# Kernel tuning notes

Measured on AMD Instinct MI355X. Metric: run time of the kernel, lower is better.

The kernel has to match this reference:

```python
import jax, jax.numpy as jnp
from jax import lax

D_MODEL = 1024
BATCH = 2
SEQ = 16384
DEPTH = 1

R_HEADS = 8
R_HEAD_DIM = 64
R_WIDTH = R_HEADS * R_HEAD_DIM
DECAY_LORA = 64
ICLR_LORA = 64
GATE_LORA = 160
LNX_EPS = 64e-5
R_COLS = 3 * R_WIDTH + DECAY_LORA + ICLR_LORA + GATE_LORA
N_Q_HEADS = 8
N_KV_HEADS = 2
GQA = N_Q_HEADS // N_KV_HEADS
HEAD_DIM = 64
N_WIDTH = N_Q_HEADS * HEAD_DIM
KV_WIDTH = N_KV_HEADS * HEAD_DIM
N_COLS = N_WIDTH + 6 * KV_WIDTH + 3 * N_Q_HEADS
CMP_BLOCK = 32
CMP_STRIDE = 16
CMP_HIDDEN = 256
SEL_BLOCK = 64
SEL_TOPK = 16
WINDOW = 512
Q_BLOCK = 128
ROPE_THETA = 500000.0
ROT_DIM = HEAD_DIM // 4
IN_COLS = R_COLS + N_COLS
MIX_WIDTH = R_WIDTH + N_WIDTH
D_FF = ((8 * D_MODEL + 3 * 256 - 1) // (3 * 256)) * 256
NORM_EPS = 1e-6
MASK = -1e30
FORCE = 1e6


def rms_norm(x, g):
    xf = x.astype(jnp.float32)
    y = xf * lax.rsqrt(jnp.mean(xf * xf, axis=-1, keepdims=True) + NORM_EPS)
    return (y * g.astype(jnp.float32)).astype(x.dtype)


def partial_rope(x, pos):
    half = ROT_DIM // 2
    inv_freq = jnp.power(jnp.float32(ROPE_THETA), -jnp.arange(half, dtype=jnp.float32) * 2.0 / ROT_DIM)
    ang = pos.astype(jnp.float32)[..., None] * inv_freq
    cos = jnp.cos(ang)[:, :, None, :]
    sin = jnp.sin(ang)[:, :, None, :]
    xf = x.astype(jnp.float32)
    x1 = xf[..., :half]
    x2 = xf[..., half:ROT_DIM]
    out = jnp.concatenate([x1 * cos - x2 * sin, x2 * cos + x1 * sin, xf[..., ROT_DIM:]], axis=-1)
    return out.astype(x.dtype)


def rwkv7_group(cols, mu_shift, w0, w2, a0, a2, g2, k_k, k_a, r_k, lnx_w, lnx_b):
    B, S, _ = cols.shape
    f32 = jnp.float32
    prev = jnp.pad(cols, ((0, 0), (1, 0), (0, 0)))[:, :-1]
    cols = cols + (prev - cols) * mu_shift
    o = 0
    r = cols[..., o:o + R_WIDTH]; o += R_WIDTH
    k = cols[..., o:o + R_WIDTH]; o += R_WIDTH
    v = cols[..., o:o + R_WIDTH]; o += R_WIDTH
    w_lat = cols[..., o:o + DECAY_LORA]; o += DECAY_LORA
    a_lat = cols[..., o:o + ICLR_LORA]; o += ICLR_LORA
    g_lat = cols[..., o:o + GATE_LORA]

    w = -jax.nn.softplus(-(w0 + jnp.tanh(w_lat) @ w2).astype(f32)) - 0.5
    decay = jnp.exp(-jnp.exp(w))
    a = jax.nn.sigmoid((a0 + a_lat @ a2).astype(f32))
    g = jax.nn.sigmoid(g_lat) @ g2
    kk = (k * k_k).astype(f32)
    k_mod = k.astype(f32) * (1.0 + (a - 1.0) * k_a.astype(f32))

    heads = lambda t: t.astype(f32).reshape(B, S, R_HEADS, R_HEAD_DIM)
    kk = heads(kk)
    kk = kk / jnp.maximum(jnp.sqrt(jnp.sum(kk * kk, axis=-1, keepdims=True)), 1e-12)
    rh, kh, vh, ah, wh = heads(r), heads(k_mod), heads(v), heads(a), heads(decay)

    def step(state, inp):
        r_t, w_t, k_t, v_t, an_t, b_t = inp
        sa = jnp.einsum('bhvk,bhk->bhv', state, an_t)
        state = state * w_t[:, :, None, :] + sa[..., None] * b_t[:, :, None, :] + v_t[..., None] * k_t[:, :, None, :]
        return state, jnp.einsum('bhvk,bhk->bhv', state, r_t)

    seq_first = lambda t: jnp.moveaxis(t, 1, 0)
    state0 = jnp.zeros((B, R_HEADS, R_HEAD_DIM, R_HEAD_DIM), f32)
    xs = (seq_first(rh), seq_first(wh), seq_first(kh), seq_first(vh), seq_first(-kk), seq_first(kk * ah))
    _, y = lax.scan(step, state0, xs)
    y = jnp.moveaxis(y, 0, 1)

    mean = jnp.mean(y, axis=-1, keepdims=True)
    var = jnp.mean(jnp.square(y - mean), axis=-1, keepdims=True)
    y = ((y - mean) * lax.rsqrt(var + LNX_EPS)).reshape(B, S, R_WIDTH) * lnx_w + lnx_b
    bonus = jnp.sum(rh * kh * r_k.astype(f32), axis=-1, keepdims=True) * vh
    y = (y + bonus.reshape(B, S, R_WIDTH)) * g
    return y.astype(cols.dtype)


def compress(t, pe, w1, b1, w2):
    B, Hk, S, D = t.shape
    n_blk = S // CMP_STRIDE
    n_sub = CMP_BLOCK // CMP_STRIDE
    n_cmp = n_blk - n_sub + 1
    blocks = t.reshape(B, Hk, n_blk, CMP_STRIDE, D)
    win = jnp.concatenate([blocks[:, :, i:i + n_cmp] for i in range(n_sub)], axis=3)
    win = (win + pe).reshape(B, Hk, n_cmp, CMP_BLOCK * D)
    return jax.nn.silu(win @ w1 + b1) @ w2


def nsa_group(cols, positions, pe_k, wk1, bk1, wk2, pe_v, wv1, bv1, wv2):
    B, S, _ = cols.shape
    f32 = jnp.float32
    scale = HEAD_DIM ** -0.5
    q = partial_rope(cols[..., :N_WIDTH].reshape(B, S, N_Q_HEADS, HEAD_DIM), positions)
    q = q.reshape(B, S, N_KV_HEADS, GQA, HEAD_DIM).transpose(0, 2, 3, 1, 4)

    def kv(i, rope):
        o = N_WIDTH + i * KV_WIDTH
        t = cols[..., o:o + KV_WIDTH].reshape(B, S, N_KV_HEADS, HEAD_DIM)
        if rope:
            t = partial_rope(t, positions)
        return t.transpose(0, 2, 1, 3)

    k_cmp, v_cmp = kv(0, False), kv(1, False)
    k_slc, v_slc = kv(2, True), kv(3, True)
    k_win, v_win = kv(4, True), kv(5, True)
    gates = jax.nn.sigmoid(cols[..., N_WIDTH + 6 * KV_WIDTH:].reshape(B, S, N_KV_HEADS, GQA, 3))
    gates = gates.transpose(0, 2, 3, 1, 4)

    kc = compress(k_cmp, pe_k, wk1, bk1, wk2)
    vc = compress(v_cmp, pe_v, wv1, bv1, wv2)
    n_cmp = kc.shape[2]
    pos_c = positions[:, CMP_BLOCK - 1::CMP_STRIDE][:, :n_cmp]
    kc = partial_rope(kc.transpose(0, 2, 1, 3), pos_c).transpose(0, 2, 1, 3)
    cmp_end = jnp.arange(n_cmp) * CMP_STRIDE + CMP_BLOCK - 1

    n_sel = S // SEL_BLOCK
    n_top = min(SEL_TOPK, n_sel)
    ks_blocks = k_slc.reshape(B, N_KV_HEADS, n_sel, SEL_BLOCK, HEAD_DIM)
    vs_blocks = v_slc.reshape(B, N_KV_HEADS, n_sel, SEL_BLOCK, HEAD_DIM)
    c_start = jnp.arange(n_cmp)[:, None] * CMP_STRIDE
    s_start = jnp.arange(n_sel)[None, :] * SEL_BLOCK
    cover = ((c_start < s_start + SEL_BLOCK) & (c_start + CMP_BLOCK > s_start)).astype(f32)
    sel_ids = jnp.arange(n_sel)
    bidx = jnp.arange(B)[:, None, None, None]
    hidx = jnp.arange(N_KV_HEADS)[None, :, None, None]

    kw_pad = jnp.pad(k_win, ((0, 0), (0, 0), (WINDOW, 0), (0, 0)))
    vw_pad = jnp.pad(v_win, ((0, 0), (0, 0), (WINDOW, 0), (0, 0)))

    def q_block(qb):
        start = qb * Q_BLOCK
        t = start + jnp.arange(Q_BLOCK)
        qq = lax.dynamic_slice_in_dim(q, start, Q_BLOCK, axis=3)
        gg = lax.dynamic_slice_in_dim(gates, start, Q_BLOCK, axis=3)

        s = jnp.einsum('bkgqd,bknd->bkgqn', qq, kc).astype(f32) * scale
        valid = cmp_end[None, :] <= t[:, None]
        p = jax.nn.softmax(jnp.where(valid, s, MASK), axis=-1)
        p = jnp.where(valid, p, 0.0)
        o_cmp = jnp.einsum('bkgqn,bknd->bkgqd', p.astype(vc.dtype), vc)

        imp = jnp.sum(p, axis=2) @ cover
        cur = t // SEL_BLOCK
        forced = (sel_ids[None] == 0) | (sel_ids[None] == cur[:, None]) | (sel_ids[None] == cur[:, None] - 1)
        score = jnp.where(forced, FORCE, jnp.where(sel_ids[None] <= cur[:, None], imp, MASK))
        _, idx = lax.top_k(score, n_top)
        k_sel = ks_blocks[bidx, hidx, idx]
        v_sel = vs_blocks[bidx, hidx, idx]
        tok = idx[..., None] * SEL_BLOCK + jnp.arange(SEL_BLOCK)
        valid = (tok <= t[:, None, None])[:, :, None]
        s = jnp.einsum('bkgqd,bkqjld->bkgqjl', qq, k_sel).astype(f32) * scale
        s = jnp.where(valid, s, MASK).reshape(B, N_KV_HEADS, GQA, Q_BLOCK, n_top * SEL_BLOCK)
        p = jax.nn.softmax(s, axis=-1).reshape(B, N_KV_HEADS, GQA, Q_BLOCK, n_top, SEL_BLOCK)
        o_sel = jnp.einsum('bkgqjl,bkqjld->bkgqd', p.astype(v_sel.dtype), v_sel)

        kw = lax.dynamic_slice_in_dim(kw_pad, start, WINDOW + Q_BLOCK, axis=2)
        vw = lax.dynamic_slice_in_dim(vw_pad, start, WINDOW + Q_BLOCK, axis=2)
        kpos = start - WINDOW + jnp.arange(WINDOW + Q_BLOCK)
        valid = (kpos[None] <= t[:, None]) & (kpos[None] > t[:, None] - WINDOW) & (kpos[None] >= 0)
        s = jnp.einsum('bkgqd,bksd->bkgqs', qq, kw).astype(f32) * scale
        p = jax.nn.softmax(jnp.where(valid, s, MASK), axis=-1)
        o_win = jnp.einsum('bkgqs,bksd->bkgqd', p.astype(vw.dtype), vw)

        o = gg[..., 0:1] * o_cmp + gg[..., 1:2] * o_sel + gg[..., 2:3] * o_win
        return o.astype(cols.dtype)

    out = lax.map(q_block, jnp.arange(S // Q_BLOCK))
    out = jnp.moveaxis(out, 0, 3).reshape(B, N_KV_HEADS, GQA, S, HEAD_DIM)
    return out.transpose(0, 3, 1, 2, 4).reshape(B, S, N_WIDTH)


def swiglu(x, w_gate, w_up, w_down):
    return (jax.nn.silu(x @ w_gate) * (x @ w_up)) @ w_down


def setup_inputs(seed: int = 0) -> dict:
    key = jax.random.key(seed)
    ks = iter(jax.random.split(key, 40))
    f32 = jnp.float32
    L = DEPTH
    nrm = lambda shape, s: jax.random.normal(next(ks), shape, f32) * s
    uni = lambda shape, lo, hi: jax.random.uniform(next(ks), shape, f32, lo, hi)
    x = nrm((BATCH, SEQ, D_MODEL), 1.0)
    positions = (jax.random.randint(next(ks), (BATCH, 1), 0, 4096, jnp.int32)
                 + jnp.arange(SEQ, dtype=jnp.int32)[None, :])
    return {
        "x": x,
        "positions": positions,
        "norm_mix": 1.0 + nrm((L, D_MODEL), 0.02),
        "w_in": nrm((L, D_MODEL, IN_COLS), D_MODEL ** -0.5),
        "mu_shift": uni((L, R_COLS), 0.0, 1.0),
        "w0": uni((L, R_WIDTH), -6.0, -1.0),
        "w2": nrm((L, DECAY_LORA, R_WIDTH), 0.1),
        "a0": nrm((L, R_WIDTH), 0.1),
        "a2": nrm((L, ICLR_LORA, R_WIDTH), 0.1),
        "g2": nrm((L, GATE_LORA, R_WIDTH), GATE_LORA ** -0.5),
        "k_k": 0.85 + nrm((L, R_WIDTH), 0.05),
        "k_a": 1.0 + nrm((L, R_WIDTH), 0.05),
        "r_k": nrm((L, R_HEADS, R_HEAD_DIM), 0.1),
        "lnx_w": 1.0 + nrm((L, R_WIDTH), 0.02),
        "lnx_b": nrm((L, R_WIDTH), 0.01),
        "pe_k": nrm((L, CMP_BLOCK, HEAD_DIM), 0.1),
        "wk1": nrm((L, CMP_BLOCK * HEAD_DIM, CMP_HIDDEN), (CMP_BLOCK * HEAD_DIM) ** -0.5),
        "bk1": nrm((L, CMP_HIDDEN), 0.01),
        "wk2": nrm((L, CMP_HIDDEN, HEAD_DIM), CMP_HIDDEN ** -0.5),
        "pe_v": nrm((L, CMP_BLOCK, HEAD_DIM), 0.1),
        "wv1": nrm((L, CMP_BLOCK * HEAD_DIM, CMP_HIDDEN), (CMP_BLOCK * HEAD_DIM) ** -0.5),
        "bv1": nrm((L, CMP_HIDDEN), 0.01),
        "wv2": nrm((L, CMP_HIDDEN, HEAD_DIM), CMP_HIDDEN ** -0.5),
        "w_out": nrm((L, MIX_WIDTH, D_MODEL), MIX_WIDTH ** -0.5),
        "norm_ffn": 1.0 + nrm((L, D_MODEL), 0.02),
        "w_gate": nrm((L, D_MODEL, D_FF), D_MODEL ** -0.5),
        "w_up": nrm((L, D_MODEL, D_FF), D_MODEL ** -0.5),
        "w_down": nrm((L, D_FF, D_MODEL), D_FF ** -0.5),
        "norm_final": 1.0 + nrm((D_MODEL,), 0.02),
    }

# ... rest of the reference not shown
```

## Files before the change

kernel.hip:

```cpp
#include <hip/hip_runtime.h>
#include <hip/hip_cooperative_groups.h>
#include <cstdio>
namespace cg = cooperative_groups;

#ifndef MK_SINGLE
#define MK_SINGLE 1
#endif

#define DI __device__ __forceinline__
typedef unsigned short bf16_t;
typedef short bf16x8 __attribute__((ext_vector_type(8)));
typedef float f32x16 __attribute__((ext_vector_type(16)));
typedef __bf16 bf2_t __attribute__((ext_vector_type(2)));
typedef float f2_t __attribute__((ext_vector_type(2)));

constexpr int T_ = 32768, S_ = 16384;
constexpr int PLD = 3200;
constexpr int QC = 1856, KVC = 2368, GC = 3136;
constexpr int DFF = 2816;
constexpr int NTHR = 256;
constexpr float QSC = 0.125f * 1.4426950408889634f;

#define MFMA32(a, b, c) __builtin_amdgcn_mfma_f32_32x32x16_bf16((a), (b), (c), 0, 0, 0)

// ... 41 lines not shown
    default: return n < 64 ? p.wv2[k * 64 + n] : 0.f;
    }
}
DI void tr_item(const P& p, int it, float* tile) {
    int job, K, N; bf16_t* dst;
    if (it < 800) { job = 0; K = 1024; N = 3200; dst = p.WinT; }
    else if (it < 1056) { job = 1; it -= 800; K = 1024; N = 1024; dst = p.WoutT; }
    else if (it < 2464) { job = 2; it -= 1056; K = 1024; N = 5632; dst = p.WguT; }
    else if (it < 3168) { job = 3; it -= 2464; K = 2816; N = 1024; dst = p.WdnT; }
    else if (it < 3176) { job = 4; it -= 3168; K = 64; N = 512; dst = p.w2T; }
    else if (it < 3184) { job = 5; it -= 3176; K = 64; N = 512; dst = p.a2T; }
    else if (it < 3208) { job = 6; it -= 3184; K = 160; N = 512; dst = p.g2T; }
    else if (it < 3336) { job = 7; it -= 3208; K = 2048; N = 256; dst = p.w1T; }
    else if (it < 3464) { job = 8; it -= 3336; K = 2048; N = 256; dst = p.w1T + 256 * 2048; }
    else if (it < 3472) { job = 9; it -= 3464; K = 256; N = 128; dst = p.wc2T; }
    else { job = 10; it -= 3472; K = 256; N = 128; dst = p.wc2T + 128 * 256; }
    const int nt = N >> 6;
    const int k0 = (it / nt) * 64, n0 = (it % nt) * 64;
    const int tid = tidx();
    __syncthreads();
#pragma unroll 4
    for (int i = 0; i < 16; ++i) {
        const int kk = i * 4 + (tid >> 6), nn = tid & 63;
        tile[kk * 65 + nn] = (k0 + kk < K) ? tr_val(p, job, k0 + kk, n0 + nn) : 0.f;
    }
    __syncthreads();
#pragma unroll 4
    for (int i = 0; i < 16; ++i) {
        const int nn = i * 4 + (tid >> 6), kk = tid & 63;
        if (k0 + kk < K) dst[(size_t)(n0 + nn) * K + k0 + kk] = f2bf(tile[kk * 65 + nn]);
    }
}
DI void b1_item(const P& p, int idx) {
    const int kv = idx >> 4, jc = idx & 15, tid = tidx();
    const float* pe = kv ? p.pe_v : p.pe_k; const float* w1 = kv ? p.wv1 : p.wk1; const float* b1 = kv ? p.bv1 : p.bk1;
    const int j = jc * 16 + (tid >> 4), kl = tid & 15;
    float s = 0.f;
    for (int i = 0; i < 128; ++i) { const int k = kl + 16 * i; s += pe[k] * w1[k * 256 + j]; }
    s += __shfl_xor(s, 1); s += __shfl_xor(s, 2); s += __shfl_xor(s, 4); s += __shfl_xor(s, 8);
    if (kl == 0) p.b1p[kv * 256 + j] = b1[j] + s;
}
DI void sincos_d(float ang, float& c, float& s) {
    double x = (double)ang;
    const double TWO_PI = 6.283185307179586476925286766559;
    double n = __builtin_rint(x * (1.0 / TWO_PI));
    double r = x - n * TWO_PI;
    double q = r * 0.25;
    double q2 = q * q;
    double sn = q * (1.0 + q2 * (-1.0 / 6 + q2 * (1.0 / 120 + q2 * (-1.0 / 5040 + q2 * (1.0 / 362880 + q2 * (-1.0 / 39916800 + q2 * (1.0 / 6227020800.0)))))));
    double cs = 1.0 + q2 * (-0.5 + q2 * (1.0 / 24 + q2 * (-1.0 / 720 + q2 * (1.0 / 40320 + q2 * (-1.0 / 3628800 + q2 * (1.0 / 479001600.0))))));
    double s2 = 2 * sn * cs, c2 = 1 - 2 * sn * sn;
    double s4 = 2 * s2 * c2, c4 = 1 - 2 * s2 * s2;
    c = (float)c4; s = (float)s4;
}
DI void cs_item(const P& p, int idx) {
    const int e = idx * 256 + tidx(), tok = e >> 3, f = e & 7;
    const float invf[8] = {1.000000000e+00f, 1.939227432e-01f, 3.760603070e-02f, 7.292664610e-03f, 1.414213562e-03f, 2.742481884e-04f, 5.318295734e-05f, 1.031338525e-05f};
    float iv = invf[0];
#pragma unroll
    for (int i = 1; i < 8; ++i) iv = (f == i) ? invf[i] : iv;
    const float ang = (float)p.pos[tok] * iv;
    float c, s; sincos_d(ang, c, s);
    p.cosT[e] = c; p.sinT[e] = s;
}
DI void rms_item(const float* src, const float* g, bf16_t* dst, int idx) {
    const int row = idx * 4 + (tidx() >> 6), lane = tidx() & 63;
    const float4* sp = (const float4*)(src + (size_t)row * 1024);
    float4 v[4]; float ss = 0.f;
#pragma unroll
    for (int i = 0; i < 4; ++i) { v[i] = sp[lane + 64 * i]; ss += v[i].x * v[i].x + v[i].y * v[i].y + v[i].z * v[i].z + v[i].w * v[i].w; }
    ss = wave_sum(ss);
    const float rs = rsqrtf(ss * (1.f / 1024.f) + 1e-6f);
#pragma unroll
    for (int i = 0; i < 4; ++i) {
        const float4 gv = ((const float4*)g)[lane + 64 * i];
        uint2 o; o.x = pack2(v[i].x * rs * gv.x, v[i].y * rs * gv.y); o.y = pack2(v[i].z * rs * gv.z, v[i].w * rs * gv.w);
        *(uint2*)(dst + (size_t)row * 1024 + (lane + 64 * i) * 4) = o;
    }
}
DI void phase0(const P& p, char* smem) {
    if (blockIdx.x == 0 && tidx() < 8) p.counter[tidx()] = 0u;
    constexpr int NTR = 3480, NB1 = 32, NCS = 1024, NXN = 8192;
    for (int it = blockIdx.x; it < NTR + NB1 + NCS + NXN; it += gridDim.x) {
        if (it < NTR) tr_item(p, it, (float*)smem);
        else if (it < NTR + NB1) b1_item(p, it - NTR);
        else if (it < NTR + NB1 + NCS) cs_item(p, it - NTR - NB1);
        else rms_item(p.x, p.norm_mix, p.A, it - NTR - NB1 - NCS);
    }
}

struct AFPlain { const bf16_t* A; int lda; DI uint4 load(int row, int k) const { return *(const uint4*)(A + (size_t)row * lda + k); } };
struct AFCmp {
    const bf16_t* base;
    DI uint4 load(int r, int k) const { int tok = 16 * r + (k >> 6); tok = tok < S_ ? tok : S_ - 1; return *(const uint4*)(base + (size_t)tok * PLD + (k & 63)); }
};

template <int KU, class AF, class EPI>
DI void gemm_tile(const AF af, const bf16_t* __restrict__ Bt, const int K, const int m0, const int n0, const EPI epi, char* smem) {
    const int tid = tidx(), wave = tid >> 6, lane = tid & 63, wm = wave >> 1, wn = wave & 1, rr = lane & 31, hh = lane >> 5;
    f32x16 acc[2][2];
#pragma unroll
    for (int a = 0; a < 2; ++a)
#pragma unroll
        for (int b = 0; b < 2; ++b)
#pragma unroll
            for (int i = 0; i < 16; ++i) acc[a][b][i] = 0.f;
    const int lrow = tid >> 3, lk = (tid & 7) * 8;
#define GLOAD(R, KO) \
    R##a0 = af.load(m0 + lrow, (KO) + lk); R##a1 = af.load(m0 + lrow + 32, (KO) + lk); R##a2 = af.load(m0 + lrow + 64, (KO) + lk); R##a3 = af.load(m0 + lrow + 96, (KO) + lk); \
    R##b0 = *(const uint4*)(Bt + (size_t)(lrow) * K + (KO) + lk); R##b1 = *(const uint4*)(Bt + (size_t)(lrow + 32) * K + (KO) + lk); \
    R##b2 = *(const uint4*)(Bt + (size_t)(lrow + 64) * K + (KO) + lk); R##b3 = *(const uint4*)(Bt + (size_t)(lrow + 96) * K + (KO) + lk);
#define GSTORE(R, SA, SB) \
    *(uint4*)&(SA)[(lrow) * 72 + lk] = R##a0; *(uint4*)&(SA)[(lrow + 32) * 72 + lk] = R##a1; *(uint4*)&(SA)[(lrow + 64) * 72 + lk] = R##a2; *(uint4*)&(SA)[(lrow + 96) * 72 + lk] = R##a3; \
    *(uint4*)&(SB)[(lrow) * 72 + lk] = R##b0; *(uint4*)&(SB)[(lrow + 32) * 72 + lk] = R##b1; *(uint4*)&(SB)[(lrow + 64) * 72 + lk] = R##b2; *(uint4*)&(SB)[(lrow + 96) * 72 + lk] = R##b3;
#define GCOMPUTE(SA, SB) \
    _Pragma("unroll") for (int ks = 0; ks < 4; ++ks) { \
        bf16x8 tf0 = *(const bf16x8*)&(SA)[(wm * 64 + rr) * 72 + ks * 16 + hh * 8], tf1 = *(const bf16x8*)&(SA)[(wm * 64 + 32 + rr) * 72 + ks * 16 + hh * 8]; \
        bf16x8 wf0 = *(const bf16x8*)&(SB)[(wn * 64 + rr) * 72 + ks * 16 + hh * 8], wf1 = *(const bf16x8*)&(SB)[(wn * 64 + 32 + rr) * 72 + ks * 16 + hh * 8]; \
        acc[0][0] = MFMA32(wf0, tf0, acc[0][0]); acc[0][1] = MFMA32(wf0, tf1, acc[0][1]); acc[1][0] = MFMA32(wf1, tf0, acc[1][0]); acc[1][1] = MFMA32(wf1, tf1, acc[1][1]); }
    uint4 Xa0, Xa1, Xa2, Xa3, Xb0, Xb1, Xb2, Xb3, Ya0, Ya1, Ya2, Ya3, Yb0, Yb1, Yb2, Yb3;
    bf16_t* const sA0 = (bf16_t*)smem; bf16_t* const sB0 = sA0 + 128 * 72; bf16_t* const sA1 = sB0 + 128 * 72; bf16_t* const sB1 = sA1 + 128 * 72;
    GLOAD(X, 0)
    GLOAD(Y, 64)
    __syncthreads();
    GSTORE(X, sA0, sB0)
    __syncthreads();
#pragma unroll KU
    for (int k0 = 0; k0 < K; k0 += 128) {
        const bool more = (k0 + 128 < K);
        if (more) { GLOAD(X, k0 + 128) }
        GCOMPUTE(sA0, sB0)
        GSTORE(Y, sA1, sB1)
        __syncthreads();
        __builtin_amdgcn_sched_barrier(0);
        if (more) { GLOAD(Y, k0 + 192) }
        GCOMPUTE(sA1, sB1)
        if (more) { GSTORE(X, sA0, sB0) }
        __syncthreads();
        __builtin_amdgcn_sched_barrier(0);
    }
#undef GLOAD
#undef GSTORE
#undef GCOMPUTE
    epi(acc, m0 + wm * 64, n0 + wn * 64, lane);
}

struct EpiProj {
    bf16_t* C;
    DI void operator()(const f32x16 (&acc)[2][2], int rowbase, int colbase, int lane) const {
        const int rr = lane & 31, hh = lane >> 5;
#pragma unroll
        for (int w = 0; w < 2; ++w)
#pragma unroll
            for (int t = 0; t < 2; ++t)
#pragma unroll
                for (int j = 0; j < 4; ++j) {
                    uint2 o; o.x = pack2(acc[w][t][4 * j], acc[w][t][4 * j + 1]); o.y = pack2(acc[w][t][4 * j + 2], acc[w][t][4 * j + 3]);
                    *(uint2*)(C + (size_t)(rowbase + t * 32 + rr) * PLD + colbase + w * 32 + j * 8 + hh * 4) = o;
                }
    }
};
struct EpiHid {
    bf16_t* H; const float* bias;
    DI void operator()(const f32x16 (&acc)[2][2], int rowbase, int colbase, int lane) const {
        const int rr = lane & 31, hh = lane >> 5;
#pragma unroll
        for (int w = 0; w < 2; ++w)
// ... 639 lines not shown
    const int wvmin = (twmin >= 31) ? ((twmin - 31) >> 4) : -1;
    const bf16_t* kcb = p.kc + (size_t)bhk * 1024 * 64;
    const bf16_t* vcb = p.vcT + (size_t)bhk * 64 * 1024;
    float m = -1e30f, l = 0.f;
    {
        auto nxt = [&](int j) -> int { return j + 1 < ntc ? j + 1 : -1; };
        auto kp = [&](int j) -> const bf16_t* { return kcb + (size_t)j * 64 * 64; };
        auto vp = [&](int j) -> const bf16_t* { return vcb + j * 64; };
        attn_pipe<false>(sm, tid, 0, nxt, kp, 64, vp, 1024, [&](int j) {
            if (j * 64 + 63 <= wvmin) attn_tile<0, false>(sm, qs, o, m, l, 0.f, 0, 0, true, lane, tokl, 0);
            else attn_tile<0, true>(sm, qs, o, m, l, 0.f, 0, vmaxi - j * 64, true, lane, tokl, 0);
        });
        const float lt = l + __shfl_xor(l, 32);
        const float inv_l = lt > 0.f ? 1.f / lt : 0.f;
        attn_pipe<true>(sm, tid, 0, nxt, kp, 64, vp, 1024, [&](int j) {
            if (j * 64 + 63 <= wvmin) attn_tile<2, false>(sm, qs, o, m, l, inv_l, 0, 0, true, lane, tokl, j * 16);
            else attn_tile<2, true>(sm, qs, o, m, l, inv_l, 0, vmaxi - j * 64, true, lane, tokl, j * 16);
        });
    }
    __syncthreads();
    const int cur = t0 >> 6;
    for (int tk = 0; tk < 8; ++tk) {
        const int tl = wave * 8 + tk;
        const float* ip = &sm.imp[tl * 256];
        unsigned nib = 0u;
        if (cur <= 15) {
#pragma unroll
            for (int e = 0; e < 4; ++e) if (lane * 4 + e <= cur) nib |= 1u << e;
        } else {
            unsigned k0, k1, k2, k3;
            {
                const float4 iv = *(const float4*)(ip + lane * 4);
                const int j0 = lane * 4;
                k0 = (j0 >= 1 && j0 <= cur - 2) ? ((__float_as_uint(iv.x) & 0xFFFFFF00u) | (unsigned)(255 - j0)) : 0u;
                k1 = (j0 + 1 <= cur - 2) ? ((__float_as_uint(iv.y) & 0xFFFFFF00u) | (unsigned)(254 - j0)) : 0u;
                k2 = (j0 + 2 <= cur - 2) ? ((__float_as_uint(iv.z) & 0xFFFFFF00u) | (unsigned)(253 - j0)) : 0u;
                k3 = (j0 + 3 <= cur - 2) ? ((__float_as_uint(iv.w) & 0xFFFFFF00u) | (unsigned)(252 - j0)) : 0u;
#pragma unroll
                for (int e = 0; e < 4; ++e) { const int j = j0 + e; if (j == 0 || j == cur || j == cur - 1) nib |= 1u << e; }
            }
            for (int r = 0; r < 13; ++r) {
                unsigned lm = k0 > k1 ? k0 : k1; const unsigned lm2 = k2 > k3 ? k2 : k3; lm = lm > lm2 ? lm : lm2;
                const unsigned wm = wave_umax(lm);
                if (k0 == wm) { k0 = 0u; nib |= 1u; }
                if (k1 == wm) { k1 = 0u; nib |= 2u; }
                if (k2 == wm) { k2 = 0u; nib |= 4u; }
                if (k3 == wm) { k3 = 0u; nib |= 8u; }
            }
        }
        atomicOr(&sm.selbits[tl * 8 + (lane >> 3)], nib << ((lane & 7) * 4));
    }
    __syncthreads();
    if (tid < 32) {
        const int w = tid >> 3, d = tid & 7; unsigned uu = 0u;
#pragma unroll
        for (int k = 0; k < 8; ++k) uu |= sm.selbits[(w * 8 + k) * 8 + d];
        sm.wunion[w * 8 + d] = uu;
    }
    if (tid < 64) {
        const int wg = tid >> 3, d = tid & 7; unsigned uu = 0u;
#pragma unroll
        for (int k = 0; k < 4; ++k) uu |= sm.selbits[(wg * 4 + k) * 8 + d];
        sm.gunion[wg * 8 + d] = uu;
    }
    __syncthreads();
    if (tid < 8) sm.bunion[tid] = sm.wunion[tid] | sm.wunion[8 + tid] | sm.wunion[16 + tid] | sm.wunion[24 + tid];
    __syncthreads();
    {
        const float g0 = GATE(0);
#pragma unroll
        for (int dt = 0; dt < 2; ++dt)
#pragma unroll
            for (int i = 0; i < 16; ++i) { park[(dt * 16 + i) * 64] = g0 * o[dt][i]; o[dt][i] = 0.f; }
    }
    {
        const bf16_t* kb = p.proj + (size_t)(b * S_) * PLD + KVC + 2 * 128 + hk * 64;
        const bf16_t* vb = p.vT + (size_t)((0 * 4 + bhk) * 64) * S_;
        m = -1e30f; l = 0.f;
        (void)kb; (void)vb; (void)m; (void)l;
        const bf16_t* kswb = p.ksw + ((size_t)bhk * 256 * 512 + lane) * 8;
        const bf16_t* vswb = p.vsw + ((size_t)bhk * 256 * 512 + lane) * 8;
        float* pbase = &sm.imp[wave * 2048];
        const int q16 = lane & 15, g4 = lane >> 4;
#pragma unroll 1
        for (int grp = 0; grp < 2; ++grp) {
            const int tokl16 = wave * 8 + grp * 4 + (q16 >> 2), t16 = t0 + tokl16, head16 = hk * 4 + (q16 & 3);
            const bf16_t* qrow = p.proj + ((size_t)b * S_ + t16) * PLD;
            const u32x4 qf0 = *(const u32x4*)(qrow + QC + head16 * 64 + g4 * 8), qf1 = *(const u32x4*)(qrow + QC + head16 * 64 + 32 + g4 * 8);
            const unsigned* gu = &sm.gunion[(wave * 2 + grp) * 8];
            auto nextg = [&](int j) -> int {
                ++j;
                while (j <= cur) {
                    const unsigned w = gu[j >> 5] >> (j & 31);
                    if (w) { j += __ffs((int)w) - 1; return j <= cur ? j : -1; }
                    j = (j | 31) + 1;
                }
                return -1;
            };
            f32x4v od0 = {0.f, 0.f, 0.f, 0.f}, od1 = od0, od2 = od0, od3 = od0;
            float lg = 0.f;
            u32x4 A0, A1, A2, A3, A4, A5, A6, A7, B0, B1, B2, B3, B4, B5, B6, B7, V0, V1, V2, V3, V4, V5, V6, V7, pf0, pf1;
#define SEL_LD8(R, BASE, JJ) { const bf16_t* b_ = (BASE) + (size_t)(JJ) * 4096; GLD16(R##0, b_); GLD16(R##1, b_ + 512); GLD16(R##2, b_ + 1024); GLD16(R##3, b_ + 1536); \
            GLD16(R##4, b_ + 2048); GLD16(R##5, b_ + 2560); GLD16(R##6, b_ + 3072); GLD16(R##7, b_ + 3584); }
#define SEL_WAIT8(R, N) asm volatile("s_waitcnt vmcnt(" #N ")" : "+v"(R##0), "+v"(R##1), "+v"(R##2), "+v"(R##3), "+v"(R##4), "+v"(R##5), "+v"(R##6), "+v"(R##7))
#define SEL_TILE(K, JJ) { \
            const int jj_ = (JJ); \
            const bool selme_ = (sm.selbits[tokl16 * 8 + (jj_ >> 5)] >> (jj_ & 31)) & 1u; \
            SEL_WAIT8(K, 16); \
            if (jj_ < cur) sel16_scores<false>(K##0, K##1, K##2, K##3, K##4, K##5, K##6, K##7, qf0, qf1, lg, 0, selme_, lane, pf0, pf1); \
            else sel16_scores<true>(K##0, K##1, K##2, K##3, K##4, K##5, K##6, K##7, qf0, qf1, lg, selme_ ? t16 - jj_ * 64 : -1, true, lane, pf0, pf1); \
            SEL_WAIT8(V, 8); \
            sel16_pv(V0, V1, V2, V3, V4, V5, V6, V7, pf0, pf1, od0, od1, od2, od3); }
            int j = nextg(-1);
            if (j >= 0) {
                SEL_LD8(A, kswb, j)
                while (true) {
                    const int jn = nextg(j);
                    SEL_LD8(V, vswb, j)
                    SEL_LD8(B, kswb, (jn >= 0 ? jn : j))
                    SEL_TILE(A, j)
                    if (jn < 0) break;
                    const int jnn = nextg(jn);
                    SEL_LD8(V, vswb, jn)
                    SEL_LD8(A, kswb, (jnn >= 0 ? jnn : jn))
                    SEL_TILE(B, jn)
                    if (jnn < 0) break;
                    j = jnn;
                }
                asm volatile("s_waitcnt vmcnt(0)" : "+v"(A0), "+v"(A1), "+v"(A2), "+v"(A3), "+v"(A4), "+v"(A5), "+v"(A6), "+v"(A7), "+v"(B0), "+v"(B1), "+v"(B2), "+v"(B3), "+v"(B4), "+v"(B5), "+v"(B6), "+v"(B7));
                asm volatile("s_waitcnt vmcnt(0)" : "+v"(V0), "+v"(V1), "+v"(V2), "+v"(V3), "+v"(V4), "+v"(V5), "+v"(V6), "+v"(V7));
            }
#undef SEL_LD8
#undef SEL_WAIT8
#undef SEL_TILE
            float lt = lg + __shfl_xor(lg, 16); lt += __shfl_xor(lt, 32);
            const float g1 = sigmoidf_(__uint_as_float((unsigned)qrow[GC + head16 * 3 + 1] << 16));
            const float sc = lt > 0.f ? g1 / lt : 0.f;
            const int r32 = grp * 16 + q16, hh32 = g4 & 1;
#pragma unroll
            for (int dt = 0; dt < 4; ++dt) {
                const f32x4v ov = dt == 0 ? od0 : (dt == 1 ? od1 : (dt == 2 ? od2 : od3));
#pragma unroll
                for (int r = 0; r < 4; ++r) {
                    const int i32 = r + 4 * ((dt & 1) * 2 + (g4 >> 1));
                    pbase[((dt >> 1) * 16 + i32) * 64 + r32 + 32 * hh32] += sc * ov[r];
                }
            }
        }
    }
    {
        const bf16_t* kb = p.proj + (size_t)(b * S_) * PLD + KVC + 4 * 128 + hk * 64;
        const bf16_t* vb = p.vT + (size_t)((1 * 4 + bhk) * 64) * S_;
        m = -1e30f; l = 0.f;
        const int jlo = (t0 >= 511) ? ((t0 - 511) >> 6) : 0, jhi = t0 >> 6;
        attn_pipe<true>(sm, tid, jlo, [&](int j) -> int { return j + 1 <= jhi ? j + 1 : -1; }, [&](int j) -> const bf16_t* { return kb + (size_t)j * 64 * PLD; }, PLD,
                        [&](int j) -> const bf16_t* { return vb + j * 64; }, S_, [&](int j) {
            if (j * 64 >= twmin + 7 - 511 && j * 64 + 63 <= twmin) attn_tile<1, false>(sm, qs, o, m, l, 0.f, 0, 0, true, lane, tokl, 0);
            else attn_tile<1, true>(sm, qs, o, m, l, 0.f, t - 511 - j * 64, t - j * 64, true, lane, tokl, 0);
        });
        const float lt = l + __shfl_xor(l, 32);
        const float sc = lt > 0.f ? GATE(2) / lt : 0.f;
#pragma unroll
        for (int dt = 0; dt < 2; ++dt)
#pragma unroll
            for (int i = 0; i < 16; ++i) o[dt][i] = park[(dt * 16 + i) * 64] + sc * o[dt][i];
    }
    bf16_t* mp = p.A + tokg * 1024 + 512 + head * 64;
#pragma unroll
    for (int dt = 0; dt < 2; ++dt)
#pragma unroll
        for (int jj = 0; jj < 4; ++jj) {
            uint2 ov; ov.x = pack2(o[dt][4 * jj], o[dt][4 * jj + 1]); ov.y = pack2(o[dt][4 * jj + 2], o[dt][4 * jj + 3]);
            *(uint2*)(mp + dt * 32 + jj * 8 + hh * 4) = ov;
        }
}

DI void phase4(const P& p, char* smem) {
    for (int su = blockIdx.x; su < 128; su += gridDim.x) scan_unit(p, su, smem);
    AttnSmem& sm = *(AttnSmem*)smem;
    while (true) {
        __syncthreads();
        if (tidx() == 0) sm.unit = (int)atomicAdd(p.counter, 1u);
        __syncthreads();
        const int u = sm.unit;
        if (u >= 2048) break;
        attn_unit(p, u, smem);
    }
}

DI void phase4b(const P& p) {
    const int tid = tidx();
    for (int it = blockIdx.x; it < T_ / 4; it += gridDim.x) {
        const int gi = it * 4 + (tid >> 6), cgp = tid & 63, h = cgp >> 3, c8 = (cgp & 7) * 8, col = cgp * 8, b = gi >> 14, s = gi & (S_ - 1);
        const float4 y0 = *(const float4*)(p.yraw + (size_t)gi * 512 + col), y1 = *(const float4*)(p.yraw + (size_t)gi * 512 + col + 4);
        float y[8] = {y0.x, y0.y, y0.z, y0.w, y1.x, y1.y, y1.z, y1.w};
        const bf16_t* sp = p.stream + ((size_t)((b * 8 + h) * S_ + s) * 6) * 64 + c8;
        float km[8], r[8], v[8], gg[8];
        unpack8(*(const uint4*)(sp + 64), km); unpack8(*(const uint4*)(sp + 256), r); unpack8(*(const uint4*)(sp + 320), v);
        unpack8(*(const uint4*)(p.gbuf + (size_t)gi * 512 + col), gg);
        float sum = 0.f, bon = 0.f;
#pragma unroll
        for (int e = 0; e < 8; ++e) { sum += y[e]; bon += r[e] * km[e] * p.r_k[col + e]; }
        sum += __shfl_xor(sum, 1); sum += __shfl_xor(sum, 2); sum += __shfl_xor(sum, 4);
        bon += __shfl_xor(bon, 1); bon += __shfl_xor(bon, 2); bon += __shfl_xor(bon, 4);
        const float mean = sum * (1.f / 64.f);
        float var = 0.f;
#pragma unroll
        for (int e = 0; e < 8; ++e) { y[e] -= mean; var += y[e] * y[e]; }
        var += __shfl_xor(var, 1); var += __shfl_xor(var, 2); var += __shfl_xor(var, 4);
        const float rs = rsqrtf(var * (1.f / 64.f) + 64e-5f);
        float o[8];
#pragma unroll
        for (int e = 0; e < 8; ++e) o[e] = (y[e] * rs * p.lnx_w[col + e] + p.lnx_b[col + e] + bon * v[e]) * gg[e];
        *(uint4*)(p.A + (size_t)gi * 1024 + col) = pack8(o);
    }
}

struct EpiFfn2 {
    float* out;
    DI void operator()(const f32x16 (&acc)[2][2], int rowbase, int colbase, int lane) const {
        const int rr = lane & 31, hh = lane >> 5;
#pragma unroll
        for (int w = 0; w < 2; ++w)
#pragma unroll
            for (int t = 0; t < 2; ++t)
#pragma unroll
                for (int j = 0; j < 4; ++j) {
                    float4* o = (float4*)(out + (size_t)(rowbase + t * 32 + rr) * 1024 + colbase + w * 32 + j * 8 + hh * 4);
                    float4 xv = *o;
                    xv.x += acc[w][t][4 * j]; xv.y += acc[w][t][4 * j + 1]; xv.z += acc[w][t][4 * j + 2]; xv.w += acc[w][t][4 * j + 3];
                    *o = xv;
// ... 85 lines not shown
#define LAS __attribute__((address_space(3)))
DI unsigned xb_ld(unsigned* p) { return __hip_atomic_load(p, __ATOMIC_RELAXED, __HIP_MEMORY_SCOPE_AGENT); }
DI unsigned xb_add(unsigned* p, unsigned v) { return __hip_atomic_fetch_add(p, v, __ATOMIC_RELAXED, __HIP_MEMORY_SCOPE_AGENT); }
DI unsigned xb_xcc_id() { return (unsigned)__builtin_amdgcn_s_getreg((3 << 11) | 20) & 0xFu; }
#define XB_SPIN(cond, bar) do { unsigned _sp = 0; while (cond) { __builtin_amdgcn_s_sleep(1); \
    if ((++_sp & 255u) == 0u) { if (xb_ld(&(bar)[XB_TMO])) break; if (_sp > XB_SPIN_CAP) { atomicAdd(&(bar)[XB_TMO], 1u); break; } } } } while (0)
struct XcdBarrier { unsigned* bar; unsigned x; volatile LAS unsigned* st; unsigned G; };
DI XcdBarrier xcd_barrier_post(unsigned* bar, volatile LAS unsigned* st, const unsigned G) {
    XcdBarrier b; b.bar = bar; b.x = xb_xcc_id(); b.st = st; b.G = G;
    if (tidx() == 0) (void)xb_add(&bar[XB_XCNT(b.x)], 1u);
    return b;
}
DI void xcd_barrier_complete(unsigned* bar, unsigned x, unsigned& nloc, unsigned& nx, const unsigned G) {
    unsigned sum, cnt, mine, sp = 0u;
    for (;;) {
        sum = 0u; cnt = 0u; mine = 0u;
#pragma unroll
        for (unsigned j = 0; j < 16; ++j) { const unsigned c = xb_ld(&bar[XB_XCNT(j)]); sum += c; cnt += (c > 0u) ? 1u : 0u; mine = (j == x) ? c : mine; }
        if (sum == G) break;
        __builtin_amdgcn_s_sleep(1);
        if ((++sp & 255u) == 0u) { if (xb_ld(&bar[XB_TMO])) break; if (sp > XB_SPIN_CAP) { atomicAdd(&bar[XB_TMO], 1u); break; } }
    }
    nloc = mine > 0u ? mine : 1u; nx = cnt > 0u ? cnt : 1u;
}
DI void xcd_barrier(const XcdBarrier& b) {
    asm volatile("s_waitcnt vmcnt(0)" ::: "memory");
    __syncthreads();
    if (tidx() == 0) {
        unsigned* bar = b.bar;
        __builtin_amdgcn_s_waitcnt(0);
        unsigned nloc = b.st[0], nx = b.st[1];
        if (nloc == 0u) { xcd_barrier_complete(bar, b.x, nloc, nx, b.G); b.st[0] = nloc; b.st[1] = nx; }
        const unsigned old = xb_add(&bar[XB_XSUB(b.x)], 1u);
        const unsigned gen = old / nloc;
        if (old + 1u == (gen + 1u) * nloc) {
            __builtin_amdgcn_fence(__ATOMIC_RELEASE, "agent");
            asm volatile("s_waitcnt vmcnt(0)" ::: "memory");
            const unsigned og = xb_add(&bar[XB_TOP], 1u);
            const unsigned tg = og / nx;
            if (og + 1u == (tg + 1u) * nx) xb_add(&bar[XB_TOPGEN], 1u);
            else XB_SPIN(xb_ld(&bar[XB_TOPGEN]) == tg, bar);
            __builtin_amdgcn_fence(__ATOMIC_ACQUIRE, "agent");
            xb_add(&bar[XB_XGEN(b.x)], 1u);
            asm volatile("s_waitcnt vmcnt(0)" ::: "memory");
        } else {
            XB_SPIN(xb_ld(&bar[XB_XGEN(b.x)]) == gen, bar);
            __builtin_amdgcn_fence(__ATOMIC_ACQUIRE, "agent");
            asm volatile("s_waitcnt vmcnt(0)" ::: "memory");
        }
    }
    __syncthreads();
}

DI void phase4_fused(const P& p, char* smem, const XcdBarrier& xb2) {
    const int tid = tidx();
    if (blockIdx.x < 128) {
        scan_unit(p, blockIdx.x, smem);
        if (tid == 0) {
            unsigned sp = 0u;
            while (xb_ld(p.counter + 4) == 0u) { __builtin_amdgcn_s_sleep(8); if (++sp > (1u << 22)) break; }
            __builtin_amdgcn_fence(__ATOMIC_ACQUIRE, "agent");
            asm volatile("s_waitcnt vmcnt(0)" ::: "memory");
        }
        __syncthreads();
    } else {
        const int lb = blockIdx.x - 128;
        for (int it = lb; it < 2560; it += 384) {
            const int mt = it / 10, nt = 15 + (it - mt * 10);
            gemm_tile<8>(AFPlain{p.A, 1024}, p.WinT + (size_t)nt * 128 * 1024, 1024, mt * 128, nt * 128, EpiProj{p.proj}, smem);
        }
        xcd_barrier(xb2);
        for (int it = lb; it < 640; it += 384) { if (it < 128) cmp1_item(p, it, smem); else rope_item(p, it - 128, smem); }
        xcd_barrier(xb2);
        for (int it = lb; it < 64; it += 384) cmp2_item(p, it, smem);
        xcd_barrier(xb2);
        if (lb == 0 && tid == 0) __hip_atomic_store(p.counter + 4, 1u, __ATOMIC_RELEASE, __HIP_MEMORY_SCOPE_AGENT);
    }
    AttnSmem& sm = *(AttnSmem*)smem;
    while (true) {
        __syncthreads();
        if (tidx() == 0) sm.unit = (int)atomicAdd(p.counter, 1u);
        __syncthreads();
        const int u = sm.unit;
        if (u >= 2048) break;
        attn_unit(p, u, smem);
    }
}

__global__ void __launch_bounds__(NTHR, 2) mega_kernel(P p) {
    __shared__ __attribute__((aligned(16))) char smem[SMEM_BYTES];
    __shared__ uint4 xb_words;
    __shared__ uint4 xb_words2;
    cg::grid_group grid = cg::this_grid();
    if (p.x == nullptr) grid.sync();
    if (tidx() == 0) { xb_words = make_uint4(0u, 0u, 0u, 0u); xb_words2 = make_uint4(0u, 0u, 0u, 0u); }
    __syncthreads();
    const XcdBarrier xb = xcd_barrier_post(p.bar, (volatile LAS unsigned*)&xb_words, gridDim.x);
    run_phase(p, 0, smem); xcd_barrier(xb);
    if (gridDim.x == 512) {
        XcdBarrier xb2; xb2.bar = p.bar + XCD_BAR_WORDS; xb2.x = xb.x; xb2.st = (volatile LAS unsigned*)&xb_words2; xb2.G = 384u;
        if (blockIdx.x >= 128 && tidx() == 0) (void)xb_add(&xb2.bar[XB_XCNT(xb2.x)], 1u);
        for (int rd = 0;; ++rd) {
            int mt, nt; if (!gemm_order(rd, 15, mt, nt)) break;
            gemm_tile<8>(AFPlain{p.A, 1024}, p.WinT + (size_t)nt * 128 * 1024, 1024, mt * 128, nt * 128, EpiProj{p.proj}, smem);
        }
        xcd_barrier(xb);
        for (int it = blockIdx.x; it < 1024; it += gridDim.x) rwkv_prep(p, it, smem);
        xcd_barrier(xb);
        phase4_fused(p, smem, xb2);
        xcd_barrier(xb);
    } else {
        run_phase(p, 1, smem); xcd_barrier(xb);
        run_phase(p, 2, smem); xcd_barrier(xb);
        run_phase(p, 3, smem); xcd_barrier(xb);
        run_phase(p, 4, smem); xcd_barrier(xb);
    }
    run_phase(p, 5, smem); xcd_barrier(xb);
    run_phase(p, 6, smem); xcd_barrier(xb);
    run_phase(p, 7, smem); xcd_barrier(xb);
    run_phase(p, 8, smem); xcd_barrier(xb);
    run_phase(p, 9, smem); xcd_barrier(xb);
    run_phase(p, 10, smem);
}
__global__ void __launch_bounds__(NTHR, 2) phase_kernel(P p, int ph) {
    __shared__ __attribute__((aligned(16))) char smem[SMEM_BYTES];
    run_phase(p, ph, smem);
}

extern "C" void kernel_launch(void* const* d_in, const int* in_sizes, int n_in, void* d_out, int out_size, void* d_ws, size_t ws_size,
                              hipStream_t stream) {
    P p{};
    p.x = (const float*)d_in[0]; p.pos = (const int*)d_in[1]; p.norm_mix = (const float*)d_in[2]; p.w_in = (const float*)d_in[3];
    p.mu = (const float*)d_in[4]; p.w0 = (const float*)d_in[5]; p.w2 = (const float*)d_in[6]; p.a0 = (const float*)d_in[7];
    p.a2 = (const float*)d_in[8]; p.g2 = (const float*)d_in[9]; p.k_k = (const float*)d_in[10]; p.k_a = (const float*)d_in[11];
    p.r_k = (const float*)d_in[12]; p.lnx_w = (const float*)d_in[13]; p.lnx_b = (const float*)d_in[14]; p.pe_k = (const float*)d_in[15];
    p.wk1 = (const float*)d_in[16]; p.bk1 = (const float*)d_in[17]; p.wk2 = (const float*)d_in[18]; p.pe_v = (const float*)d_in[19];
    p.wv1 = (const float*)d_in[20]; p.bv1 = (const float*)d_in[21]; p.wv2 = (const float*)d_in[22]; p.w_out = (const float*)d_in[23];
    p.norm_ffn = (const float*)d_in[24]; p.w_gate = (const float*)d_in[25]; p.w_up = (const float*)d_in[26]; p.w_down = (const float*)d_in[27];
    p.norm_final = (const float*)d_in[28];
    p.out = (float*)d_out;
    char* ws = (char*)d_ws;
    size_t off = 0;
    auto take = [&](size_t bytes) { char* r = ws + off; off += (bytes + 255) & ~(size_t)255; return r; };
    p.WinT = (bf16_t*)take((size_t)3200 * 1024 * 2);
    p.WoutT = (bf16_t*)take((size_t)1024 * 1024 * 2);
    p.WguT = (bf16_t*)take((size_t)5632 * 1024 * 2);
    p.WdnT = (bf16_t*)take((size_t)1024 * DFF * 2);
    p.w2T = (bf16_t*)take(512 * 64 * 2);
    p.a2T = (bf16_t*)take(512 * 64 * 2);
    p.g2T = (bf16_t*)take(512 * 160 * 2);
    p.w1T = (bf16_t*)take((size_t)2 * 256 * 2048 * 2);
    p.wc2T = (bf16_t*)take(2 * 128 * 256 * 2);
    p.b1p = (float*)take(512 * 4);
    p.cosT = (float*)take((size_t)T_ * 8 * 4);
    p.sinT = (float*)take((size_t)T_ * 8 * 4);
    p.counter = (unsigned*)take(256);
    p.bar = (unsigned*)take(2 * XCD_BAR_WORDS * 4);
    off = (size_t)32 << 20;
    p.A = (bf16_t*)take((size_t)T_ * 1024 * 2);
    p.proj = (bf16_t*)take((size_t)T_ * PLD * 2);
    p.stream = (bf16_t*)take((size_t)T_ * 8 * 384 * 2);
    p.ksw = (bf16_t*)take((size_t)4 * 256 * 4096 * 2);
    p.vsw = (bf16_t*)take((size_t)4 * 256 * 4096 * 2);
    if (off > ws_size) fprintf(stderr, "workspace too small: need %zu have %zu\n", off, ws_size);
    char* ob = (char*)d_out;
    p.gbuf = (bf16_t*)ob;
    p.yraw = (float*)(ob + ((size_t)32 << 20));
    p.vT = (bf16_t*)(ob + ((size_t)96 << 20));
// ... 23 lines not shown
```

Measured before the change: 3.162 ms.

## Merge selection-attention token groups into one K/V pass and defer transposes

```diff
diff --git a/kernel.hip b/kernel.hip
--- a/kernel.hip
+++ b/kernel.hip
@@ -147,7 +147,7 @@
     if (blockIdx.x == 0 && tidx() < 8) p.counter[tidx()] = 0u;
     constexpr int NTR = 3480, NB1 = 32, NCS = 1024, NXN = 8192;
     for (int it = blockIdx.x; it < NTR + NB1 + NCS + NXN; it += gridDim.x) {
-        if (it < NTR) tr_item(p, it, (float*)smem);
+        if (it < NTR) { if (gridDim.x != 512 || it < 800 || it >= 3168) tr_item(p, it, (float*)smem); }
         else if (it < NTR + NB1) b1_item(p, it - NTR);
         else if (it < NTR + NB1 + NCS) cs_item(p, it - NTR - NB1);
         else rms_item(p.x, p.norm_mix, p.A, it - NTR - NB1 - NCS);
@@ -953,45 +953,53 @@
         const bf16_t* vswb = p.vsw + ((size_t)bhk * 256 * 512 + lane) * 8;
         float* pbase = &sm.imp[wave * 2048];
         const int q16 = lane & 15, g4 = lane >> 4;
-#pragma unroll 1
-        for (int grp = 0; grp < 2; ++grp) {
-            const int tokl16 = wave * 8 + grp * 4 + (q16 >> 2), t16 = t0 + tokl16, head16 = hk * 4 + (q16 & 3);
-            const bf16_t* qrow = p.proj + ((size_t)b * S_ + t16) * PLD;
-            const u32x4 qf0 = *(const u32x4*)(qrow + QC + head16 * 64 + g4 * 8), qf1 = *(const u32x4*)(qrow + QC + head16 * 64 + 32 + g4 * 8);
-            const unsigned* gu = &sm.gunion[(wave * 2 + grp) * 8];
-            auto nextg = [&](int j) -> int {
-                ++j;
-                while (j <= cur) {
-                    const unsigned w = gu[j >> 5] >> (j & 31);
-                    if (w) { j += __ffs((int)w) - 1; return j <= cur ? j : -1; }
-                    j = (j | 31) + 1;
-                }
-                return -1;
-            };
-            f32x4v od0 = {0.f, 0.f, 0.f, 0.f}, od1 = od0, od2 = od0, od3 = od0;
-            float lg = 0.f;
-            u32x4 A0, A1, A2, A3, A4, A5, A6, A7, B0, B1, B2, B3, B4, B5, B6, B7, V0, V1, V2, V3, V4, V5, V6, V7, pf0, pf1;
+        const int tl0 = wave * 8 + (q16 >> 2), tl1 = tl0 + 4, tt0_ = t0 + tl0, tt1_ = t0 + tl1, head16 = hk * 4 + (q16 & 3);
+        const bf16_t* qrow0 = p.proj + ((size_t)b * S_ + tt0_) * PLD;
+        const bf16_t* qrow1 = p.proj + ((size_t)b * S_ + tt1_) * PLD;
+        const u32x4 qa0 = *(const u32x4*)(qrow0 + QC + head16 * 64 + g4 * 8), qa1 = *(const u32x4*)(qrow0 + QC + head16 * 64 + 32 + g4 * 8);
+        const u32x4 qb0 = *(const u32x4*)(qrow1 + QC + head16 * 64 + g4 * 8), qb1 = *(const u32x4*)(qrow1 + QC + head16 * 64 + 32 + g4 * 8);
+        auto nextw = [&](int j) -> int {
+            ++j;
+            while (j <= cur) {
+                const unsigned w = sm.wunion[wave * 8 + (j >> 5)] >> (j & 31);
+                if (w) { j += __ffs((int)w) - 1; return j <= cur ? j : -1; }
+                j = (j | 31) + 1;
+            }
+            return -1;
+        };
+        const f32x4v z4 = {0.f, 0.f, 0.f, 0.f};
+        f32x4v oa0 = z4, oa1 = z4, oa2 = z4, oa3 = z4, ob0 = z4, ob1 = z4, ob2 = z4, ob3 = z4;
+        float la = 0.f, lb = 0.f;
+        u32x4 A0, A1, A2, A3, A4, A5, A6, A7, B0, B1, B2, B3, B4, B5, B6, B7, V0, V1, V2, V3, V4, V5, V6, V7;
+        u32x4 pa0 = {0u, 0u, 0u, 0u}, pa1 = pa0, pb0 = pa0, pb1 = pa0;
 #define SEL_LD8(R, BASE, JJ) { const bf16_t* b_ = (BASE) + (size_t)(JJ) * 4096; GLD16(R##0, b_); GLD16(R##1, b_ + 512); GLD16(R##2, b_ + 1024); GLD16(R##3, b_ + 1536); \
-            GLD16(R##4, b_ + 2048); GLD16(R##5, b_ + 2560); GLD16(R##6, b_ + 3072); GLD16(R##7, b_ + 3584); }
+        GLD16(R##4, b_ + 2048); GLD16(R##5, b_ + 2560); GLD16(R##6, b_ + 3072); GLD16(R##7, b_ + 3584); }
 #define SEL_WAIT8(R, N) asm volatile("s_waitcnt vmcnt(" #N ")" : "+v"(R##0), "+v"(R##1), "+v"(R##2), "+v"(R##3), "+v"(R##4), "+v"(R##5), "+v"(R##6), "+v"(R##7))
 #define SEL_TILE(K, JJ) { \
-            const int jj_ = (JJ); \
-            const bool selme_ = (sm.selbits[tokl16 * 8 + (jj_ >> 5)] >> (jj_ & 31)) & 1u; \
-            SEL_WAIT8(K, 16); \
-            if (jj_ < cur) sel16_scores<false>(K##0, K##1, K##2, K##3, K##4, K##5, K##6, K##7, qf0, qf1, lg, 0, selme_, lane, pf0, pf1); \
-            else sel16_scores<true>(K##0, K##1, K##2, K##3, K##4, K##5, K##6, K##7, qf0, qf1, lg, selme_ ? t16 - jj_ * 64 : -1, true, lane, pf0, pf1); \
-            SEL_WAIT8(V, 8); \
-            sel16_pv(V0, V1, V2, V3, V4, V5, V6, V7, pf0, pf1, od0, od1, od2, od3); }
-            int j = nextg(-1);
+        const int jj_ = (JJ); \
+        const bool needa_ = (sm.gunion[(wave * 2 + 0) * 8 + (jj_ >> 5)] >> (jj_ & 31)) & 1u, needb_ = (sm.gunion[(wave * 2 + 1) * 8 + (jj_ >> 5)] >> (jj_ & 31)) & 1u; \
+        const bool sela_ = (sm.selbits[tl0 * 8 + (jj_ >> 5)] >> (jj_ & 31)) & 1u, selb_ = (sm.selbits[tl1 * 8 + (jj_ >> 5)] >> (jj_ & 31)) & 1u; \
+        SEL_WAIT8(K, 16); \
+        if (needa_) { \
+            if (jj_ < cur) sel16_scores<false>(K##0, K##1, K##2, K##3, K##4, K##5, K##6, K##7, qa0, qa1, la, 0, sela_, lane, pa0, pa1); \
+            else sel16_scores<true>(K##0, K##1, K##2, K##3, K##4, K##5, K##6, K##7, qa0, qa1, la, sela_ ? tt0_ - jj_ * 64 : -1, true, lane, pa0, pa1); } \
+        if (needb_) { \
+            if (jj_ < cur) sel16_scores<false>(K##0, K##1, K##2, K##3, K##4, K##5, K##6, K##7, qb0, qb1, lb, 0, selb_, lane, pb0, pb1); \
+            else sel16_scores<true>(K##0, K##1, K##2, K##3, K##4, K##5, K##6, K##7, qb0, qb1, lb, selb_ ? tt1_ - jj_ * 64 : -1, true, lane, pb0, pb1); } \
+        SEL_WAIT8(V, 8); \
+        if (needa_) sel16_pv(V0, V1, V2, V3, V4, V5, V6, V7, pa0, pa1, oa0, oa1, oa2, oa3); \
+        if (needb_) sel16_pv(V0, V1, V2, V3, V4, V5, V6, V7, pb0, pb1, ob0, ob1, ob2, ob3); }
+        {
+            int j = nextw(-1);
             if (j >= 0) {
                 SEL_LD8(A, kswb, j)
                 while (true) {
-                    const int jn = nextg(j);
+                    const int jn = nextw(j);
                     SEL_LD8(V, vswb, j)
                     SEL_LD8(B, kswb, (jn >= 0 ? jn : j))
                     SEL_TILE(A, j)
                     if (jn < 0) break;
-                    const int jnn = nextg(jn);
+                    const int jnn = nextw(jn);
                     SEL_LD8(V, vswb, jn)
                     SEL_LD8(A, kswb, (jnn >= 0 ? jnn : jn))
                     SEL_TILE(B, jn)
@@ -1001,23 +1009,23 @@
                 asm volatile("s_waitcnt vmcnt(0)" : "+v"(A0), "+v"(A1), "+v"(A2), "+v"(A3), "+v"(A4), "+v"(A5), "+v"(A6), "+v"(A7), "+v"(B0), "+v"(B1), "+v"(B2), "+v"(B3), "+v"(B4), "+v"(B5), "+v"(B6), "+v"(B7));
                 asm volatile("s_waitcnt vmcnt(0)" : "+v"(V0), "+v"(V1), "+v"(V2), "+v"(V3), "+v"(V4), "+v"(V5), "+v"(V6), "+v"(V7));
             }
+        }
 #undef SEL_LD8
 #undef SEL_WAIT8
 #undef SEL_TILE
-            float lt = lg + __shfl_xor(lg, 16); lt += __shfl_xor(lt, 32);
-            const float g1 = sigmoidf_(__uint_as_float((unsigned)qrow[GC + head16 * 3 + 1] << 16));
-            const float sc = lt > 0.f ? g1 / lt : 0.f;
-            const int r32 = grp * 16 + q16, hh32 = g4 & 1;
-#pragma unroll
-            for (int dt = 0; dt < 4; ++dt) {
-                const f32x4v ov = dt == 0 ? od0 : (dt == 1 ? od1 : (dt == 2 ? od2 : od3));
-#pragma unroll
-                for (int r = 0; r < 4; ++r) {
-                    const int i32 = r + 4 * ((dt & 1) * 2 + (g4 >> 1));
-                    pbase[((dt >> 1) * 16 + i32) * 64 + r32 + 32 * hh32] += sc * ov[r];
-                }
-            }
-        }
+#define SEL_FIN(GRP, LG, QROW, O0, O1, O2, O3) { \
+        float lt_ = (LG) + __shfl_xor((LG), 16); lt_ += __shfl_xor(lt_, 32); \
+        const float g1_ = sigmoidf_(__uint_as_float((unsigned)(QROW)[GC + head16 * 3 + 1] << 16)); \
+        const float sc_ = lt_ > 0.f ? g1_ / lt_ : 0.f; \
+        const int r32_ = (GRP) * 16 + q16, hh32_ = g4 & 1; \
+        _Pragma("unroll") for (int dt = 0; dt < 4; ++dt) { \
+            const f32x4v ov_ = dt == 0 ? O0 : (dt == 1 ? O1 : (dt == 2 ? O2 : O3)); \
+            _Pragma("unroll") for (int r = 0; r < 4; ++r) { \
+                const int i32_ = r + 4 * ((dt & 1) * 2 + (g4 >> 1)); \
+                pbase[((dt >> 1) * 16 + i32_) * 64 + r32_ + 32 * hh32_] += sc_ * ov_[r]; } } }
+        SEL_FIN(0, la, qrow0, oa0, oa1, oa2, oa3)
+        SEL_FIN(1, lb, qrow1, ob0, ob1, ob2, ob3)
+#undef SEL_FIN
     }
     {
         const bf16_t* kb = p.proj + (size_t)(b * S_) * PLD + KVC + 4 * 128 + hk * 64;
@@ -1269,8 +1277,9 @@
         if (tidx() == 0) sm.unit = (int)atomicAdd(p.counter, 1u);
         __syncthreads();
         const int u = sm.unit;
-        if (u >= 2048) break;
-        attn_unit(p, u, smem);
+        if (u >= 2048 + 2368) break;
+        if (u < 2048) attn_unit(p, u, smem);
+        else tr_item(p, 800 + (u - 2048), (float*)smem);
     }
 }
 
```

Measured after the change: 3.100 ms. -2.0%, faster.
